# Kernel tuning notes

Measured on AMD Instinct MI355X. Metric: run time of the kernel, lower is better.

The kernel has to match this reference:

```python
"""One layer of a bidirectional hybrid encoder trunk (Hymba-style parallel head groups).

Layer (pre-RMSNorm residual, three sub-layers):
  1. hybrid mixer: h = RMSNorm(x); one combined input projection h @ w_in whose columns are split into
     [RG-LRU x-branch | RG-LRU gate branch | MLA q-latent | MLA kv-latent | MLA shared rope key].
     Group A: bidirectional RG-LRU (forward: causal width-4 depthwise conv + forward scan; backward:
     anti-causal width-4 conv + reverse scan; separate params per direction; directions summed) gated by GeLU.
     Group B: multi-head latent attention (low-rank q / kv, decoupled shared rotary key), QK-norm,
     full bidirectional softmax attention swept over 128-query blocks.
     Each group output is RMS-normalised, concatenated over groups, one output projection.
  2. memory cross-attention: 4 heads from RMSNorm(x) into RMSNorm(mem) (256 tokens), QK-norm, no rotary.
  3. ConvFFN: SwiGLU MLP with a centred width-3 depthwise conv between up-projection and activation.
Inputs: x (BATCH, SEQ, D_MODEL) f32, mem (BATCH, 256, D_MODEL) f32, positions (BATCH, SEQ) int32,
plus per-layer parameters stacked along a leading DEPTH axis. Output: (BATCH, SEQ, D_MODEL).
"""
import jax, jax.numpy as jnp
from jax import lax

D_MODEL = 1024
BATCH = 2
SEQ = 8192
DEPTH = 1

MEM_LEN = 256
EPS = 1e-6
LRU_WIDTH = 512
LRU_BLOCKS = 8
LRU_BLOCK = LRU_WIDTH // LRU_BLOCKS
CONV_WIDTH = 4
LRU_C = 8.0
MLA_HEADS = 8
QK_NOPE = 64
QK_ROPE = 32
QK_HEAD = QK_NOPE + QK_ROPE
V_DIM = 64
Q_LORA = 256
KV_LORA = 128
MLA_WIDTH = MLA_HEADS * V_DIM
ROPE_THETA = 10000.0
Q_BLOCK = 128
MIX_WIDTH = LRU_WIDTH + MLA_WIDTH
OFF_Y = LRU_WIDTH
OFF_CQ = 2 * LRU_WIDTH
OFF_CKV = OFF_CQ + Q_LORA
OFF_KR = OFF_CKV + KV_LORA
IN_COLS = OFF_KR + QK_ROPE
MEM_HEADS = 4
MEM_HEAD_DIM = 128
MEM_WIDTH = MEM_HEADS * MEM_HEAD_DIM
D_FF = 2816
FFN_CONV = 3


def rms_norm(x, g):
    xf = x.astype(jnp.float32)
    y = xf * lax.rsqrt(jnp.mean(xf * xf, axis=-1, keepdims=True) + EPS)
    return (y * g.astype(jnp.float32)).astype(x.dtype)


def depthwise_conv(x, w, b, left, right):
    S = x.shape[1]
    xp = jnp.pad(x, ((0, 0), (left, right), (0, 0)))
    out = xp[:, 0:S] * w[0] + b
    for k in range(1, w.shape[0]):
        out = out + xp[:, k:k + S] * w[k]
    return out


def rope_tables(positions):
    inv = ROPE_THETA ** (-jnp.arange(0, QK_ROPE, 2, dtype=jnp.float32) / QK_ROPE)
    ang = positions.astype(jnp.float32)[..., None] * inv
    return jnp.cos(ang), jnp.sin(ang)


def apply_rope(t, cos, sin):
    half = QK_ROPE // 2
    c = cos[:, :, None, :].astype(t.dtype)
    s = sin[:, :, None, :].astype(t.dtype)
    t1, t2 = t[..., :half], t[..., half:]
    return jnp.concatenate([t1 * c - t2 * s, t1 * s + t2 * c], axis=-1)


def block_diag(x, w):
    B_, S_, _ = x.shape
    xb = x.reshape(B_, S_, LRU_BLOCKS, LRU_BLOCK)
    return jnp.einsum('bsnc,ncd->bsnd', xb, w).reshape(B_, S_, LRU_WIDTH)


def rg_lru(x, w_a, b_a, w_i, b_i, lam, reverse):
    r = jax.nn.sigmoid((block_diag(x, w_a) + b_a).astype(jnp.float32))
    i = jax.nn.sigmoid((block_diag(x, w_i) + b_i).astype(jnp.float32))
    log_a = -LRU_C * r * jax.nn.softplus(-lam.astype(jnp.float32))
    a = jnp.exp(log_a)
    mult = jnp.sqrt(-jnp.expm1(2.0 * log_a))
    b = mult * (i * x.astype(jnp.float32))

    def combine(lhs, rhs):
        a_l, b_l = lhs
        a_r, b_r = rhs
        return a_l * a_r, a_r * b_l + b_r

    _, h = lax.associative_scan(combine, (a, b), reverse=reverse, axis=1)
    return h


def mla_attention(proj, cos, sin, q_a_norm, w_uq, kv_a_norm, w_ukv, q_norm, k_norm):
    B_, S_, _ = proj.shape
    c_q = rms_norm(proj[..., OFF_CQ:OFF_CKV], q_a_norm)
    c_kv = rms_norm(proj[..., OFF_CKV:OFF_KR], kv_a_norm)
    k_rope = proj[..., OFF_KR:IN_COLS]
    q = (c_q @ w_uq).reshape(B_, S_, MLA_HEADS, QK_HEAD)
    kv = (c_kv @ w_ukv).reshape(B_, S_, MLA_HEADS, QK_NOPE + V_DIM)
    k_nope, v = kv[..., :QK_NOPE], kv[..., QK_NOPE:]
    k_rope_h = jnp.broadcast_to(k_rope[:, :, None, :], (B_, S_, MLA_HEADS, QK_ROPE))
    k = jnp.concatenate([k_nope, k_rope_h], axis=-1)
    q = rms_norm(q, q_norm)
    k = rms_norm(k, k_norm)
    q = jnp.concatenate([q[..., :QK_NOPE], apply_rope(q[..., QK_NOPE:], cos, sin)], axis=-1)
    k = jnp.concatenate([k[..., :QK_NOPE], apply_rope(k[..., QK_NOPE:], cos, sin)], axis=-1)
    scale = QK_HEAD ** -0.5
    kh = k.transpose(0, 2, 1, 3)
    vh = v.transpose(0, 2, 1, 3)
    nb = S_ // Q_BLOCK
    qb = q.transpose(0, 2, 1, 3).reshape(B_, MLA_HEADS, nb, Q_BLOCK, QK_HEAD).transpose(2, 0, 1, 3, 4)

    def attend(q_blk):
        s = jnp.einsum('bhqd,bhkd->bhqk', q_blk, kh).astype(jnp.float32) * scale
        p = jax.nn.softmax(s, axis=-1)
        return jnp.einsum('bhqk,bhkd->bhqd', p.astype(vh.dtype), vh)

    o = lax.map(attend, qb)
    return o.transpose(1, 0, 3, 2, 4).reshape(B_, S_, MLA_WIDTH)


def memory_cross_attention(h, mem_n, w_q, w_kv, q_norm, k_norm, w_o):
    B_, S_, _ = h.shape
    M = mem_n.shape[1]
    q = (h @ w_q).reshape(B_, S_, MEM_HEADS, MEM_HEAD_DIM)
    kv = mem_n @ w_kv
    k = kv[..., :MEM_WIDTH].reshape(B_, M, MEM_HEADS, MEM_HEAD_DIM)
    v = kv[..., MEM_WIDTH:].reshape(B_, M, MEM_HEADS, MEM_HEAD_DIM)
    q = rms_norm(q, q_norm)
    k = rms_norm(k, k_norm)
    s = jnp.einsum('bqhd,bkhd->bhqk', q, k).astype(jnp.float32) * (MEM_HEAD_DIM ** -0.5)
    p = jax.nn.softmax(s, axis=-1)
    o = jnp.einsum('bhqk,bkhd->bqhd', p.astype(v.dtype), v).reshape(B_, S_, MEM_WIDTH)
    return o @ w_o


def hybrid_layer(x, mem, cos, sin, attn_norm, w_in, lru_conv_w, lru_conv_b, lru_w_a, lru_b_a,
                 lru_w_i, lru_b_i, lru_lambda, q_a_norm, w_uq, kv_a_norm, w_ukv, mla_q_norm,
                 mla_k_norm, lru_out_norm, mla_out_norm, w_out, mem_attn_norm, mem_norm, w_mem_q,
                 w_mem_kv, mem_q_norm, mem_k_norm, w_mem_o, ffn_norm, w_up, ffn_conv_w, ffn_conv_b,
                 w_down):
    h = rms_norm(x, attn_norm)
    proj = h @ w_in
    xr = proj[..., :OFF_Y]
    yg = proj[..., OFF_Y:OFF_CQ]
    xf = depthwise_conv(xr, lru_conv_w[0], lru_conv_b[0], CONV_WIDTH - 1, 0)
    xb = depthwise_conv(xr, lru_conv_w[1], lru_conv_b[1], 0, CONV_WIDTH - 1)
    hf = rg_lru(xf, lru_w_a[0], lru_b_a[0], lru_w_i[0], lru_b_i[0], lru_lambda[0], False)
    hb = rg_lru(xb, lru_w_a[1], lru_b_a[1], lru_w_i[1], lru_b_i[1], lru_lambda[1], True)
    lru_out = (hf + hb).astype(x.dtype) * jax.nn.gelu(yg)
    mla_out = mla_attention(proj, cos, sin, q_a_norm, w_uq, kv_a_norm, w_ukv, mla_q_norm, mla_k_norm)
    mixed = jnp.concatenate([rms_norm(lru_out, lru_out_norm), rms_norm(mla_out, mla_out_norm)], axis=-1)
    x = x + mixed @ w_out
    x = x + memory_cross_attention(rms_norm(x, mem_attn_norm), rms_norm(mem, mem_norm),
                                   w_mem_q, w_mem_kv, mem_q_norm, mem_k_norm, w_mem_o)
    gu = rms_norm(x, ffn_norm) @ w_up
    gu = depthwise_conv(gu, ffn_conv_w, ffn_conv_b, FFN_CONV // 2, FFN_CONV // 2)
    g, u = gu[..., :D_FF], gu[..., D_FF:]
    x = x + (jax.nn.silu(g) * u) @ w_down
    return x


def setup_inputs(seed: int = 0) -> dict:
    key = jax.random.key(seed)
    ks = iter(jax.random.split(key, 40))
    f32 = jnp.float32

    def w(shape, fan_in):
        return jax.random.normal(next(ks), (DEPTH,) + shape, f32) * (fan_in ** -0.5)

    def gain(shape):
        return 1.0 + 0.05 * jax.random.normal(next(ks), (DEPTH,) + shape, f32)

    def bias(shape):
        return 0.01 * jax.random.normal(next(ks), (DEPTH,) + shape, f32)

    x = jax.random.normal(next(ks), (BATCH, SEQ, D_MODEL), f32)
    mem = jax.random.normal(next(ks), (BATCH, MEM_LEN, D_MODEL), f32)
    positions = jnp.broadcast_to(jnp.arange(SEQ, dtype=jnp.int32)[None, :], (BATCH, SEQ))
    u = jax.random.uniform(next(ks), (DEPTH, 2, LRU_WIDTH), f32, 0.9, 0.999)
    s = u ** (1.0 / LRU_C)
    lru_lambda = jnp.log(s) - jnp.log1p(-s)
    return {
        "x": x,
        "mem": mem,
        "positions": positions,
        "attn_norm": gain((D_MODEL,)),
        "w_in": w((D_MODEL, IN_COLS), D_MODEL),
        "lru_conv_w": w((2, CONV_WIDTH, LRU_WIDTH), CONV_WIDTH),
        "lru_conv_b": bias((2, LRU_WIDTH)),
        "lru_w_a": w((2, LRU_BLOCKS, LRU_BLOCK, LRU_BLOCK), LRU_BLOCK),
        "lru_b_a": bias((2, LRU_WIDTH)),
        "lru_w_i": w((2, LRU_BLOCKS, LRU_BLOCK, LRU_BLOCK), LRU_BLOCK),
        "lru_b_i": bias((2, LRU_WIDTH)),
        "lru_lambda": lru_lambda,
        "q_a_norm": gain((Q_LORA,)),
        "w_uq": w((Q_LORA, MLA_HEADS * QK_HEAD), Q_LORA),
        "kv_a_norm": gain((KV_LORA,)),
        "w_ukv": w((KV_LORA, MLA_HEADS * (QK_NOPE + V_DIM)), KV_LORA),
        "mla_q_norm": gain((QK_HEAD,)),
        "mla_k_norm": gain((QK_HEAD,)),
        "lru_out_norm": gain((LRU_WIDTH,)),
        "mla_out_norm": gain((MLA_WIDTH,)),
        "w_out": w((MIX_WIDTH, D_MODEL), MIX_WIDTH),
        "mem_attn_norm": gain((D_MODEL,)),
        "mem_norm": gain((D_MODEL,)),
        "w_mem_q": w((D_MODEL, MEM_WIDTH), D_MODEL),
        "w_mem_kv": w((D_MODEL, 2 * MEM_WIDTH), D_MODEL),
        "mem_q_norm": gain((MEM_HEAD_DIM,)),
        "mem_k_norm": gain((MEM_HEAD_DIM,)),
        "w_mem_o": w((MEM_WIDTH, D_MODEL), MEM_WIDTH),
        "ffn_norm": gain((D_MODEL,)),
        "w_up": w((D_MODEL, 2 * D_FF), D_MODEL),
        "ffn_conv_w": w((FFN_CONV, 2 * D_FF), FFN_CONV),
        "ffn_conv_b": bias((2 * D_FF,)),
        "w_down": w((D_FF, D_MODEL), D_FF),
    }


def reference(x, mem, positions, attn_norm, w_in, lru_conv_w, lru_conv_b, lru_w_a, lru_b_a,
              lru_w_i, lru_b_i, lru_lambda, q_a_norm, w_uq, kv_a_norm, w_ukv, mla_q_norm,
              mla_k_norm, lru_out_norm, mla_out_norm, w_out, mem_attn_norm, mem_norm, w_mem_q,
              w_mem_kv, mem_q_norm, mem_k_norm, w_mem_o, ffn_norm, w_up, ffn_conv_w, ffn_conv_b,
              w_down):
    cos, sin = rope_tables(positions)
    for l in range(DEPTH):
        x = hybrid_layer(x, mem, cos, sin, attn_norm[l], w_in[l], lru_conv_w[l], lru_conv_b[l],
                         lru_w_a[l], lru_b_a[l], lru_w_i[l], lru_b_i[l], lru_lambda[l],
                         q_a_norm[l], w_uq[l], kv_a_norm[l], w_ukv[l], mla_q_norm[l],
                         mla_k_norm[l], lru_out_norm[l], mla_out_norm[l], w_out[l],
                         mem_attn_norm[l], mem_norm[l], w_mem_q[l], w_mem_kv[l], mem_q_norm[l],
                         mem_k_norm[l], w_mem_o[l], ffn_norm[l], w_up[l], ffn_conv_w[l],
                         ffn_conv_b[l], w_down[l])
    return x
```

## Files before the change

### kernel.hip

```cpp
#include <hip/hip_runtime.h>
#include <hip/hip_cooperative_groups.h>
#include <cstdio>
#include <cstdint>
namespace cg = cooperative_groups;

#ifndef FAST_GEMM
#define FAST_GEMM 1
#endif
#ifndef FAST_ATTN
#define FAST_ATTN 1
#endif

namespace pg8 {
#define PG8_LAS __attribute__((address_space(3)))
typedef unsigned short bf16_t;
typedef short bf16x8 __attribute__((ext_vector_type(8)));
typedef float f32x4 __attribute__((ext_vector_type(4)));
typedef unsigned u32x4 __attribute__((ext_vector_type(4)));
constexpr int BM = 256, BK = 64, HALF = 128, HTB = HALF * BK * 2  , STAGE_BYTES = 8 * HTB, NXCD = 8, WGM = 8;

__host__ __device__ __forceinline__ int lds_byte(int r, int c) { const int st = (r >> 4) * 2 + (c >> 5), rr = r & 15, cc = c & 31, ob = rr * 64 + cc * 2; return st * 1024 + (ob ^ (((ob >> 9) & 1) << 5)); }
__host__ __device__ __forceinline__ void stage_rc(int b, int& R, int& C) { const int st = b / 1024, sb = b % 1024, swz = sb ^ (((sb >> 9) & 1) << 5); R = (st >> 1) * 16 + swz / 64; C = (st & 1) * 32 + (swz % 64) / 2; }
__host__ __device__ __forceinline__ int perm32(int rho) { const int n = rho >> 4, i = rho & 15; return 8 * (i >> 2) + 4 * n + (i & 3); }

// ... 416 lines not shown
#pragma unroll
      for (int d = 0; d < DV; ++d) o[d] = o[d] * al + p * pg8::bf2f(Vh[(long)k * ldv + d]); }
    const float il = 1.0f / l;
#pragma unroll
    for (int d = 0; d < DV; ++d) Ob[(long)tid * ldo + d] = (bf16_t)(cvtpk(o[d] * il, 0.f) & 0xffffu);
  }
  __syncthreads();
}
}

using pg8::bf16_t; using pg8::f32x4; using pg8::u32x4; using pg8::u32x2; using pg8::bf16x8; using pg8::bf2f; using pg8::bflo; using pg8::bfhi; using pg8::cvt_pk_bf16;
#define LAS __attribute__((address_space(3)))
constexpr int NBATCH = 2, SEQ = 8192, T = NBATCH * SEQ, DM = 1024, MEMLEN = 256, TM = NBATCH * MEMLEN;
constexpr int PROJ_LD = 1536, IN_COLS = 1440, DFF = 2816, DFF2 = 5632;
constexpr int NTHR = 512, NWAVES = 8;
constexpr float EPS = 1e-6f;
constexpr size_t MiB = 1u << 20;
constexpr size_t WS_SS = 1 * MiB, WS_WIN = 2 * MiB, WS_WUQ = 5 * MiB, WS_WUKV = 5 * MiB + 512 * 1024, WS_WG = 6 * MiB, WS_WOUT = 7 * MiB, WS_WMQ = 9 * MiB, WS_WMKV = 10 * MiB,
                 WS_WMO = 12 * MiB, WS_WUP = 13 * MiB, WS_WDN = 24 * MiB, WS_MEMN = 30 * MiB, WS_MEMKV = 31 * MiB, WS_XB = 32 * MiB, WS_KN = 32 * MiB, WS_AGG = 56 * MiB,
                 WS_PROJ = 64 * MiB, WS_CQ = 112 * MiB, WS_CKV = 120 * MiB, WS_XC = 124 * MiB, WS_QRAW = 156 * MiB, WS_KVRAW = 180 * MiB, WS_QN = 112 * MiB, WS_MLA = 136 * MiB,
                 WS_AMIX = 156 * MiB, WS_QMEM = 112 * MiB, WS_OMEM = 128 * MiB, WS_GU = 64 * MiB, WS_HID = 152 * MiB, WS_END = 240 * MiB;
constexpr int LDS_BYTES = 147456, LDSCTL_OFF = 131072, MISC_OFF = LDSCTL_OFF + 320;
constexpr size_t WS_BAR = 65536, BAR_ZERO_BYTES = 16384;

struct Args { const void* in[33]; float* out; unsigned char* ws; int ph_lo, ph_hi; };

struct Ctx {
    LAS unsigned char* lds; char* ldsg;
    int tid, lane, wave, bid, G;
};
#define WSP(type, off) ((type*)(args.ws + (off)))

#define XB_TMO      128
#define XB_XCNT(j)  (256  + 64 * (j))
#define XB_XSUB(j)  (1280 + 64 * (j))
#define XB_XGEN(j)  (2304 + 64 * (j))
#define XB_TOP      3328
#define XB_TOPGEN   3392
#define XCD_BAR_WORDS 3456
#define XB_SPIN_CAP (1u << 18)

__device__ __forceinline__ unsigned xb_ld(unsigned* p)              { return __hip_atomic_load(p, __ATOMIC_RELAXED, __HIP_MEMORY_SCOPE_AGENT); }
__device__ __forceinline__ unsigned xb_add(unsigned* p, unsigned v) { return __hip_atomic_fetch_add(p, v, __ATOMIC_RELAXED, __HIP_MEMORY_SCOPE_AGENT); }
__device__ __forceinline__ unsigned xb_xcc_id() { return (unsigned)__builtin_amdgcn_s_getreg((3 << 11) | 20) & 0xFu; }
#define XB_SPIN(cond, bar) do { unsigned _sp = 0; while (cond) { __builtin_amdgcn_s_sleep(1); \
    if ((++_sp & 255u) == 0u) { if (xb_ld(&(bar)[XB_TMO])) break; if (_sp > XB_SPIN_CAP) { atomicAdd(&(bar)[XB_TMO], 1u); break; } } } } while (0)

struct XcdBarrier {
    unsigned* bar; unsigned x;
    volatile LAS unsigned* st;
};

__device__ __forceinline__ XcdBarrier xcd_barrier_post(unsigned* bar, volatile LAS unsigned* st) {
    XcdBarrier b; b.bar = bar; b.x = xb_xcc_id(); b.st = st;
    if (threadIdx.x == 0) (void)xb_add(&bar[XB_XCNT(b.x)], 1u);
    return b;
}
__device__ __forceinline__ void xcd_barrier_complete(unsigned* bar, unsigned x, unsigned& nloc, unsigned& nx) {
    const unsigned G = gridDim.x * gridDim.y * gridDim.z;
    unsigned sum, cnt, mine, sp = 0u;
    for (;;) {
        sum = 0u; cnt = 0u; mine = 0u;
#pragma unroll
        for (unsigned j = 0; j < 16; ++j) { const unsigned c = xb_ld(&bar[XB_XCNT(j)]); sum += c; cnt += (c > 0u) ? 1u : 0u; mine = (j == x) ? c : mine; }
        if (sum == G) break;
        __builtin_amdgcn_s_sleep(1);
        if ((++sp & 255u) == 0u) { if (xb_ld(&bar[XB_TMO])) break; if (sp > XB_SPIN_CAP) { atomicAdd(&bar[XB_TMO], 1u); break; } }
    }
    nloc = mine > 0u ? mine : 1u; nx = cnt > 0u ? cnt : 1u;
}

__device__ __forceinline__ void xcd_barrier(const XcdBarrier& b) {
    asm volatile("s_waitcnt vmcnt(0)" ::: "memory");
    __syncthreads();
    if (threadIdx.x == 0) {
        unsigned* bar = b.bar;
        __builtin_amdgcn_s_waitcnt(0);
        unsigned nloc = b.st[0], nx = b.st[1];
        if (nloc == 0u) { xcd_barrier_complete(bar, b.x, nloc, nx); b.st[0] = nloc; b.st[1] = nx; }
        const unsigned old = xb_add(&bar[XB_XSUB(b.x)], 1u);
        const unsigned gen = old / nloc;
        if (old + 1u == (gen + 1u) * nloc) {
            __builtin_amdgcn_fence(__ATOMIC_RELEASE, "agent");
            asm volatile("s_waitcnt vmcnt(0)" ::: "memory");
            const unsigned og = xb_add(&bar[XB_TOP], 1u);
            const unsigned tg = og / nx;
            if (og + 1u == (tg + 1u) * nx) xb_add(&bar[XB_TOPGEN], 1u);
            else XB_SPIN(xb_ld(&bar[XB_TOPGEN]) == tg, bar);
            __builtin_amdgcn_fence(__ATOMIC_ACQUIRE, "agent");
            xb_add(&bar[XB_XGEN(b.x)], 1u);
            asm volatile("s_waitcnt vmcnt(0)" ::: "memory");
        } else {
            XB_SPIN(xb_ld(&bar[XB_XGEN(b.x)]) == gen, bar);
            __builtin_amdgcn_fence(__ATOMIC_ACQUIRE, "agent");
            asm volatile("s_waitcnt vmcnt(0)" ::: "memory");
        }
    }
    __syncthreads();
}


__device__ __forceinline__ float wave_sum(float v) {
#pragma unroll
    for (int o = 1; o < 64; o <<= 1) v += __shfl_xor(v, o);
    return v;
}
__device__ __forceinline__ u32x4 pack8(const float* v) { u32x4 w; w.x = cvt_pk_bf16(v[0], v[1]); w.y = cvt_pk_bf16(v[2], v[3]); w.z = cvt_pk_bf16(v[4], v[5]); w.w = cvt_pk_bf16(v[6], v[7]); return w; }
__device__ __forceinline__ void unpack8(const u32x4 w, float* v) { v[0] = bflo(w.x); v[1] = bfhi(w.x); v[2] = bflo(w.y); v[3] = bfhi(w.y); v[4] = bflo(w.z); v[5] = bfhi(w.z); v[6] = bflo(w.w); v[7] = bfhi(w.w); }

__device__ __forceinline__ void p0_transpose_item(const float* W, const float* gain, int K, int N, bf16_t* WT, LAS float* scr, int item, int lane) {
    const int nblk = N / 32, kb = item / nblk, nb = item % nblk, k0 = 64 * kb, n0 = 32 * nb;
#pragma unroll 8
    for (int i = 0; i < 32; ++i) { const int kk = 2 * i + (lane >> 5); float v = W[(size_t)(k0 + kk) * N + n0 + (lane & 31)]; if (gain) v *= gain[k0 + kk]; scr[kk * 33 + (lane & 31)] = v; }
    asm volatile("s_waitcnt lgkmcnt(0)" ::: "memory");
    const int cch = lane & 7;
#pragma unroll
    for (int j = 0; j < 4; ++j) { const int n = (lane >> 3) + 8 * j; const LAS float* s = scr + (8 * cch) * 33 + n;
        u32x4 o; o.x = cvt_pk_bf16(s[0 * 33], s[1 * 33]); o.y = cvt_pk_bf16(s[2 * 33], s[3 * 33]); o.z = cvt_pk_bf16(s[4 * 33], s[5 * 33]); o.w = cvt_pk_bf16(s[6 * 33], s[7 * 33]);
        *(u32x4*)(WT + (size_t)(n0 + n) * K + k0 + 8 * cch) = o; }
    asm volatile("s_waitcnt lgkmcnt(0)" ::: "memory");
}
__device__ __forceinline__ void norm_row_1024(const float* xrow, const float* gain, bf16_t* orow, int lane) {
    const f32x4* xr = (const f32x4*)xrow + lane; const f32x4* gr = (const f32x4*)gain + lane;
    f32x4 v[4]; float s = 0.f;
#pragma unroll
    for (int j = 0; j < 4; ++j) { v[j] = xr[64 * j]; s += (v[j][0] * v[j][0] + v[j][1] * v[j][1]) + (v[j][2] * v[j][2] + v[j][3] * v[j][3]); }
    const float rs = 1.0f / sqrtf(wave_sum(s) * (1.0f / 1024.0f) + EPS);
#pragma unroll
    for (int j = 0; j < 4; ++j) { const f32x4 g = gr[64 * j]; u32x2 w; w.x = cvt_pk_bf16(v[j][0] * rs * g[0], v[j][1] * rs * g[1]); w.y = cvt_pk_bf16(v[j][2] * rs * g[2], v[j][3] * rs * g[3]);
        *((u32x2*)orow + lane + 64 * j) = w; }
}
__device__ __forceinline__ void phase0(Ctx& c, const Args& args) {
    LAS float* scr = (LAS float*)(c.lds + c.wave * 16384);
    const int gw = c.bid * NWAVES + c.wave, NGW = c.G * NWAVES;
    constexpr int I_IN = 16 * 45, I_UQ = 4 * 24, I_UKV = 2 * 32, I_OUT = 16 * 32, I_MQ = 16 * 16, I_MKV = 16 * 32, I_MO = 8 * 32, I_UP = 16 * 176, I_DN = 44 * 32;
    constexpr int NITEMS = I_IN + I_UQ + I_UKV + I_OUT + I_MQ + I_MKV + I_MO + I_UP + I_DN;
    for (int it = gw; it < NITEMS; it += NGW) {
        int r = it;
        if (r < I_IN) { p0_transpose_item(((const float*)args.in[4]), nullptr, 1024, IN_COLS, WSP(bf16_t, WS_WIN), scr, r, c.lane); continue; } r -= I_IN;
        if (r < I_UQ) { p0_transpose_item(((const float*)args.in[13]), nullptr, 256, 768, WSP(bf16_t, WS_WUQ), scr, r, c.lane); continue; } r -= I_UQ;
        if (r < I_UKV) { p0_transpose_item(((const float*)args.in[15]), nullptr, 128, 1024, WSP(bf16_t, WS_WUKV), scr, r, c.lane); continue; } r -= I_UKV;
        if (r < I_OUT) { p0_transpose_item(((const float*)args.in[20]), nullptr, 1024, 1024, WSP(bf16_t, WS_WOUT), scr, r, c.lane); continue; } r -= I_OUT;
        if (r < I_MQ) { p0_transpose_item(((const float*)args.in[23]), ((const float*)args.in[21]), 1024, 512, WSP(bf16_t, WS_WMQ), scr, r, c.lane); continue; } r -= I_MQ;
        if (r < I_MKV) { p0_transpose_item(((const float*)args.in[24]), nullptr, 1024, 1024, WSP(bf16_t, WS_WMKV), scr, r, c.lane); continue; } r -= I_MKV;
        if (r < I_MO) { p0_transpose_item(((const float*)args.in[27]), nullptr, 512, 1024, WSP(bf16_t, WS_WMO), scr, r, c.lane); continue; } r -= I_MO;
        if (r < I_UP) { p0_transpose_item(((const float*)args.in[29]), ((const float*)args.in[28]), 1024, DFF2, WSP(bf16_t, WS_WUP), scr, r, c.lane); continue; } r -= I_UP;
        p0_transpose_item(((const float*)args.in[32]), nullptr, DFF, 1024, WSP(bf16_t, WS_WDN), scr, r, c.lane);
    }
    const int gt = c.bid * NTHR + c.tid, NGT = c.G * NTHR;
    for (int i = gt; i < (PROJ_LD - IN_COLS) * 1024 / 8; i += NGT) *((u32x4*)(WSP(bf16_t, WS_WIN) + (size_t)IN_COLS * 1024) + i) = (u32x4){0u, 0u, 0u, 0u};
    for (int i = gt; i < 8 * 256 * 128; i += NGT) {
        const int k = i & 127, n = (i >> 7) & 255, grp = i >> 15, d = grp >> 2, png = grp & 3;
        const int gate = n >> 7, cl = n & 127, blk_n = cl >> 6, dout = cl & 63, blk_k = k >> 6, cin = k & 63;
        float v = 0.f;
        if (blk_n == blk_k) { const float* W = gate ? ((const float*)args.in[9]) : ((const float*)args.in[7]); v = W[((size_t)(d * 8 + png * 2 + blk_n) * 64 + cin) * 64 + dout]; }
        WSP(bf16_t, WS_WG)[i] = (bf16_t)(cvt_pk_bf16(v, 0.f) & 0xffffu);
    }
    for (int i = gt; i < 1024; i += NGT) WSP(float, 0)[i] = -8.0f * log1pf(expf(-((const float*)args.in[11])[i]));
    for (int m = gw; m < T + TM; m += NGW) {
        if (m < T) norm_row_1024(((const float*)args.in[0]) + (size_t)m * DM, ((const float*)args.in[3]), WSP(bf16_t, WS_XB) + (size_t)m * DM, c.lane);
        else norm_row_1024(((const float*)args.in[1]) + (size_t)(m - T) * DM, ((const float*)args.in[22]), WSP(bf16_t, WS_MEMN) + (size_t)(m - T) * DM, c.lane);
    }
}

__device__ __forceinline__ void phase2(Ctx& c, const Args& args) {
    const int gw = c.bid * NWAVES + c.wave, NGW = c.G * NWAVES, lane = c.lane;
    const bf16_t* proj = WSP(bf16_t, WS_PROJ);
    for (int row = gw; row < T + TM; row += NGW) {
        if (row >= T) {
            bf16_t* kp = WSP(bf16_t, WS_MEMKV) + (size_t)(row - T) * 1024 + lane * 8; float v[8]; unpack8(*(const u32x4*)kp, v);
            float s = 0.f;
#pragma unroll
            for (int e = 0; e < 8; ++e) s += v[e] * v[e];
            s += __shfl_xor(s, 1); s += __shfl_xor(s, 2); s += __shfl_xor(s, 4); s += __shfl_xor(s, 8);
            const float rs = 1.0f / sqrtf(s * (1.0f / 128.0f) + EPS);
#pragma unroll
            for (int e = 0; e < 8; ++e) v[e] *= rs * ((const float*)args.in[26])[(lane & 15) * 8 + e];
            *(u32x4*)kp = pack8(v);
            continue;
        }
        const bf16_t* pr = proj + (size_t)row * PROJ_LD;
        {
            const u32x2 w = *(const u32x2*)(pr + 1024 + lane * 4); float v[4] = {bflo(w.x), bfhi(w.x), bflo(w.y), bfhi(w.y)};
            const float rs = 1.0f / sqrtf(wave_sum((v[0] * v[0] + v[1] * v[1]) + (v[2] * v[2] + v[3] * v[3])) * (1.0f / 256.0f) + EPS);
            const f32x4 g = *(const f32x4*)(((const float*)args.in[12]) + lane * 4); u32x2 o; o.x = cvt_pk_bf16(v[0] * rs * g[0], v[1] * rs * g[1]); o.y = cvt_pk_bf16(v[2] * rs * g[2], v[3] * rs * g[3]);
            *(u32x2*)(WSP(bf16_t, WS_CQ) + (size_t)row * 256 + lane * 4) = o;
        }
        {
            const unsigned w = *(const unsigned*)(pr + 1280 + lane * 2); const float v0 = bflo(w), v1 = bfhi(w);
            const float rs = 1.0f / sqrtf(wave_sum(v0 * v0 + v1 * v1) * (1.0f / 128.0f) + EPS);
            *(unsigned*)(WSP(bf16_t, WS_CKV) + (size_t)row * 128 + lane * 2) = cvt_pk_bf16(v0 * rs * ((const float*)args.in[14])[lane * 2], v1 * rs * ((const float*)args.in[14])[lane * 2 + 1]);
        }
        {
            const int t = row & (SEQ - 1), ch = lane * 8;
            float xs[7][8];
#pragma unroll
            for (int dt = -3; dt <= 3; ++dt) { const int tt = t + dt;
                if (tt >= 0 && tt < SEQ) unpack8(*(const u32x4*)(pr + (long)dt * PROJ_LD + ch), xs[dt + 3]);
                else {
#pragma unroll
                    for (int e = 0; e < 8; ++e) xs[dt + 3][e] = 0.f; } }
            float of[8], ob[8];
#pragma unroll
            for (int e = 0; e < 8; ++e) { of[e] = ((const float*)args.in[6])[ch + e]; ob[e] = ((const float*)args.in[6])[512 + ch + e]; }
#pragma unroll
            for (int k = 0; k < 4; ++k)
#pragma unroll
                for (int e = 0; e < 8; ++e) { of[e] += ((const float*)args.in[5])[(0 * 4 + k) * 512 + ch + e] * xs[k][e]; ob[e] += ((const float*)args.in[5])[(1 * 4 + k) * 512 + ch + e] * xs[3 + k][e]; }
            *(u32x4*)(WSP(bf16_t, WS_XC) + (size_t)row * 512 + ch) = pack8(of);
            *(u32x4*)(WSP(bf16_t, WS_XC) + ((size_t)T + row) * 512 + ch) = pack8(ob);
        }
    }
}

__device__ __forceinline__ void phase4(Ctx& c, const Args& args) {
    const int gw = c.bid * NWAVES + c.wave, NGW = c.G * NWAVES, lane = c.lane, h = lane >> 3, sub = lane & 7;
    const bf16_t* proj = WSP(bf16_t, WS_PROJ); const bf16_t* qraw = WSP(bf16_t, WS_QRAW); const bf16_t* kvraw = WSP(bf16_t, WS_KVRAW);
    bf16_t* Qn = WSP(bf16_t, WS_QN); bf16_t* Kn = WSP(bf16_t, WS_KN);
    for (int row = gw; row < T; row += NGW) {
        const float posf = (float)((const int*)args.in[2])[row]; float cs[2], sn[2];
#pragma unroll
        for (int jj = 0; jj < 2; ++jj) { const int j = 2 * sub + jj; const float inv = exp2f(-(float)j * 0.8304820237218406f);
            const float ang = posf * inv; const double rev = (double)ang * 0.15915494309189535; const float fr = (float)(rev - rint(rev));
            cs[jj] = __builtin_amdgcn_cosf(fr); sn[jj] = __builtin_amdgcn_sinf(fr); }
#pragma unroll
        for (int which = 0; which < 2; ++which) {
            const bf16_t* np = which ? kvraw + (size_t)row * 1024 + h * 128 + sub * 8 : qraw + (size_t)row * 768 + h * 96 + sub * 8;
            const bf16_t* rp = which ? proj + (size_t)row * PROJ_LD + 1408 + 2 * sub : qraw + (size_t)row * 768 + h * 96 + 64 + 2 * sub;
            const float* gain = which ? ((const float*)args.in[17]) : ((const float*)args.in[16]);
            float v[8]; unpack8(*(const u32x4*)np, v); const unsigned r1 = *(const unsigned*)rp, r2 = *(const unsigned*)(rp + 16);
            float t1[2] = {bflo(r1), bfhi(r1)}, t2[2] = {bflo(r2), bfhi(r2)};
            float s = (t1[0] * t1[0] + t1[1] * t1[1]) + (t2[0] * t2[0] + t2[1] * t2[1]);
#pragma unroll
            for (int e = 0; e < 8; ++e) s += v[e] * v[e];
            s += __shfl_xor(s, 1); s += __shfl_xor(s, 2); s += __shfl_xor(s, 4);
            const float rs = 1.0f / sqrtf(s * (1.0f / 96.0f) + EPS);
#pragma unroll
            for (int e = 0; e < 8; ++e) v[e] *= rs * gain[sub * 8 + e];
#pragma unroll
            for (int jj = 0; jj < 2; ++jj) { t1[jj] *= rs * gain[64 + 2 * sub + jj]; t2[jj] *= rs * gain[80 + 2 * sub + jj]; }
            float o1[2], o2[2];
#pragma unroll
            for (int jj = 0; jj < 2; ++jj) { o1[jj] = t1[jj] * cs[jj] - t2[jj] * sn[jj]; o2[jj] = t1[jj] * sn[jj] + t2[jj] * cs[jj]; }
            bf16_t* op = (which ? Kn : Qn) + (size_t)row * 768 + h * 96;
            *(u32x4*)(op + sub * 8) = pack8(v);
            *(unsigned*)(op + 64 + 2 * sub) = cvt_pk_bf16(o1[0], o1[1]);
            *(unsigned*)(op + 80 + 2 * sub) = cvt_pk_bf16(o2[0], o2[1]);
        }
    }
    const unsigned* Gt = (const unsigned*)args.out; float2* agg = WSP(float2, WS_AGG);
    for (int it = c.bid; it < 512; it += c.G) {
        const int d = it >> 8, chunk = it & 255; const unsigned* gp = Gt + ((size_t)d * T + (size_t)chunk * 64) * 512 + c.tid;
        float sl = 0.f, bv = 0.f;
#pragma unroll 16
        for (int i = 0; i < 64; ++i) { const int tt = d ? 63 - i : i; const unsigned w = gp[(size_t)tt * 512]; const float la = bflo(w); sl += la; bv = __expf(la) * bv + bfhi(w); }
        agg[(size_t)it * 512 + c.tid] = make_float2(sl, bv);
    }
}

__device__ __forceinline__ float gelu_tanh(float y) { const float u = 0.7978845608028654f * (y + 0.044715f * y * y * y); const float th = 1.0f - 2.0f / (__expf(2.0f * u) + 1.0f); return 0.5f * y * (1.0f + th); }
__device__ __forceinline__ void phase6(Ctx& c, const Args& args) {
    const unsigned* Gt = (const unsigned*)args.out; const float2* agg = WSP(float2, WS_AGG); const bf16_t* proj = WSP(bf16_t, WS_PROJ);
    LAS float* hl = (LAS float*)c.lds;
    bf16_t* amix = WSP(bf16_t, WS_AMIX); const bf16_t* mla = WSP(bf16_t, WS_MLA);
    const int ch = c.tid;
    for (int chunk = c.bid; chunk < 256; chunk += c.G) {
        const int b = chunk >> 7, cc = chunk & 127;
        float cf = 0.f, cb = 0.f;
#pragma unroll 8
        for (int q = 0; q < cc; ++q) { const float2 a = agg[((size_t)b * 128 + q) * 512 + ch]; cf = __expf(a.x) * cf + a.y; }
#pragma unroll 8
        for (int q = 127; q > cc; --q) { const float2 a = agg[((size_t)256 + b * 128 + q) * 512 + ch]; cb = __expf(a.x) * cb + a.y; }
        const size_t row0 = (size_t)chunk * 64;
        { const unsigned* gp = Gt + row0 * 512 + ch; float hcur = cf;
#pragma unroll 16
          for (int i = 0; i < 64; ++i) { const unsigned w = gp[(size_t)i * 512]; hcur = __expf(bflo(w)) * hcur + bfhi(w); hl[i * 512 + ch] = hcur; } }
        { const unsigned* gp = Gt + ((size_t)T + row0) * 512 + ch; const bf16_t* yp = proj + row0 * PROJ_LD + 512 + ch; float hcur = cb;
#pragma unroll 16
          for (int i = 63; i >= 0; --i) { const unsigned w = gp[(size_t)i * 512]; hcur = __expf(bflo(w)) * hcur + bfhi(w); const float y = bf2f(yp[(size_t)i * PROJ_LD]);
              hl[i * 512 + ch] = (hl[i * 512 + ch] + hcur) * gelu_tanh(y); } }
        __syncthreads();
#pragma unroll
        for (int rr = 0; rr < 8; ++rr) { const int r = c.wave * 8 + rr; const size_t row = row0 + r;
            float v[8]; { const LAS f32x4* p = (const LAS f32x4*)(hl + r * 512 + c.lane * 8); const f32x4 a = p[0], bq = p[1]; v[0] = a[0]; v[1] = a[1]; v[2] = a[2]; v[3] = a[3]; v[4] = bq[0]; v[5] = bq[1]; v[6] = bq[2]; v[7] = bq[3]; }
            float s = 0.f;
#pragma unroll
            for (int e = 0; e < 8; ++e) s += v[e] * v[e];
            float rs = 1.0f / sqrtf(wave_sum(s) * (1.0f / 512.0f) + EPS);
#pragma unroll
            for (int e = 0; e < 8; ++e) v[e] *= rs * ((const float*)args.in[18])[c.lane * 8 + e];
            *(u32x4*)(amix + row * 1024 + c.lane * 8) = pack8(v);
            unpack8(*(const u32x4*)(mla + row * 512 + c.lane * 8), v); s = 0.f;
#pragma unroll
            for (int e = 0; e < 8; ++e) s += v[e] * v[e];
            rs = 1.0f / sqrtf(wave_sum(s) * (1.0f / 512.0f) + EPS);
#pragma unroll
            for (int e = 0; e < 8; ++e) v[e] *= rs * ((const float*)args.in[19])[c.lane * 8 + e];
            *(u32x4*)(amix + row * 1024 + 512 + c.lane * 8) = pack8(v);
        }
        __syncthreads();
    }
}

__device__ __forceinline__ void phase12(Ctx& c, const Args& args, int bsel) {
    const bf16_t* gu = WSP(bf16_t, WS_GU); bf16_t* hid = WSP(bf16_t, WS_HID) + (size_t)bsel * SEQ * DFF;
    const int NI = SEQ * (DFF / 8);
    for (int it = c.bid * NTHR + c.tid; it < NI; it += c.G * NTHR) {
        const int t = it / (DFF / 8), j = (it % (DFF / 8)) * 8;
        float g[8], u[8];
#pragma unroll
        for (int e = 0; e < 8; ++e) { g[e] = ((const float*)args.in[31])[j + e]; u[e] = ((const float*)args.in[31])[DFF + j + e]; }
#pragma unroll
        for (int k = 0; k < 3; ++k) { const int tt = t + k - 1; if (tt < 0 || tt >= SEQ) continue;
            float a[8], bq[8]; unpack8(*(const u32x4*)(gu + (size_t)tt * DFF2 + j), a); unpack8(*(const u32x4*)(gu + (size_t)tt * DFF2 + DFF + j), bq);
#pragma unroll
            for (int e = 0; e < 8; ++e) { g[e] += ((const float*)args.in[30])[(size_t)k * DFF2 + j + e] * a[e]; u[e] += ((const float*)args.in[30])[(size_t)k * DFF2 + DFF + j + e] * bq[e]; } }
        float o[8];
#pragma unroll
        for (int e = 0; e < 8; ++e) o[e] = g[e] / (1.0f + __expf(-g[e])) * u[e];
        *(u32x4*)(hid + (size_t)t * DFF + j) = pack8(o);
    }
}

template <class Epi, class Sched> __device__ __forceinline__ void run_gemm(Ctx& c, const pg8::Gemm g, const Sched& S, const Epi& E) {
#if FAST_GEMM
    pg8::gemm_phase<Epi, Sched, true, true>(c.lds, g, S, E);
#else
    pg8::gemm_naive<Epi, Sched>(g, S, E);
#endif
}
__device__ __forceinline__ pg8::Sched2 sched1(Ctx& c, const void* A, const void* B, int nM, int nN, int lda, int ldb) {
    pg8::Sched2 s; s.a = pg8::Job{(const char*)A, (const char*)B, nM, nN}; s.b = pg8::Job{nullptr, nullptr, 0, 0}; s.G = c.G; s.c = c.bid; s.lda = lda; s.ldb = ldb; return s;
}
template <int DQK, int DV, bool QNORM> __device__ __forceinline__ void run_attn(Ctx& c, const bf16_t* Qb, int ldq, const bf16_t* Kh, int ldk, const bf16_t* Vh, int ldv, bf16_t* Ob, int ldo, int seq, float scale, const float* qg) {
#if FAST_ATTN
    att::attn_unit<DQK, DV, QNORM>(Qb, ldq, Kh, ldk, Vh, ldv, Ob, ldo, seq, scale, qg, c.ldsg);
#else
    att::attn_unit_naive<DQK, DV, QNORM>(Qb, ldq, Kh, ldk, Vh, ldv, Ob, ldo, seq, scale, qg, c.ldsg);
#endif
}

__device__ __forceinline__ void ph1(Ctx& c, const Args& args) {
    pg8::Sched2 S; S.a = pg8::Job{(const char*)WSP(bf16_t, WS_XB), (const char*)WSP(bf16_t, WS_WIN), T / 256, PROJ_LD / 256};
    S.b = pg8::Job{(const char*)WSP(bf16_t, WS_MEMN), (const char*)WSP(bf16_t, WS_WMKV), TM / 256, 4}; S.G = c.G; S.c = c.bid; S.lda = 1024; S.ldb = 1024;
    pg8::EpiBf<false> E{WSP(bf16_t, WS_PROJ), PROJ_LD, WSP(bf16_t, WS_MEMKV), 1024, nullptr};
    run_gemm(c, pg8::Gemm{1024, 1024, 1024}, S, E);
}
__device__ __forceinline__ void ph3(Ctx& c, const Args& args) {
    { pg8::Sched2 S = sched1(c, WSP(bf16_t, WS_CQ), WSP(bf16_t, WS_WUQ), T / 256, 3, 256, 256); pg8::EpiBf<false> E{WSP(bf16_t, WS_QRAW), 768, nullptr, 0, nullptr}; run_gemm(c, pg8::Gemm{256, 256, 256}, S, E); }
    { pg8::Sched2 S = sched1(c, WSP(bf16_t, WS_CKV), WSP(bf16_t, WS_WUKV), T / 256, 4, 128, 128); pg8::EpiBf<false> E{WSP(bf16_t, WS_KVRAW), 1024, nullptr, 0, nullptr}; run_gemm(c, pg8::Gemm{128, 128, 128}, S, E); }
    { pg8::GateOrder S{(const char*)WSP(bf16_t, WS_XC), (const char*)WSP(bf16_t, WS_WG), (size_t)T * 512 * 2, c.G, c.bid};
      pg8::EpiGates E{WSP(bf16_t, WS_XC), ((const float*)args.in[8]), ((const float*)args.in[10]), WSP(float, 0), (unsigned*)args.out, T}; run_gemm(c, pg8::Gemm{128, 512, 128}, S, E); }
}
__device__ __forceinline__ void ph5(Ctx& c, const Args& args) {
    for (int L = c.bid; L < 512; L += c.G) { const int bh = (L >> 8) * 8 + (L & 7), qb = (L & 255) >> 3; const int b = bh >> 3, h = bh & 7;
        run_attn<96, 64, false>(c, WSP(bf16_t, WS_QN) + ((size_t)b * SEQ + qb * 256) * 768 + h * 96, 768, WSP(bf16_t, WS_KN) + (size_t)b * SEQ * 768 + h * 96, 768,
                                WSP(bf16_t, WS_KVRAW) + (size_t)b * SEQ * 1024 + h * 128 + 64, 1024, WSP(bf16_t, WS_MLA) + ((size_t)b * SEQ + qb * 256) * 512 + h * 64, 512, SEQ, 0.10206207261596575f, nullptr); }
}
__device__ __forceinline__ void ph7(Ctx& c, const Args& args) {
    pg8::Sched2 S = sched1(c, WSP(bf16_t, WS_AMIX), WSP(bf16_t, WS_WOUT), T / 256, 4, 1024, 1024); pg8::EpiResid<true> E{((const float*)args.in[0]), args.out, WSP(bf16_t, WS_XB), WSP(float, WS_SS)};
    run_gemm(c, pg8::Gemm{1024, 1024, 1024}, S, E);
}
__device__ __forceinline__ void ph8(Ctx& c, const Args& args) {
    pg8::Sched2 S = sched1(c, WSP(bf16_t, WS_XB), WSP(bf16_t, WS_WMQ), T / 256, 2, 1024, 1024); pg8::EpiBf<true> E{WSP(bf16_t, WS_QMEM), 512, nullptr, 0, WSP(float, WS_SS)};
    run_gemm(c, pg8::Gemm{1024, 1024, 1024}, S, E);
}
__device__ __forceinline__ void ph9(Ctx& c, const Args& args) {
    for (int L = c.bid; L < 256; L += c.G) { const int rb = L >> 2, h = L & 3, b = rb >> 5;
        run_attn<128, 128, true>(c, WSP(bf16_t, WS_QMEM) + (size_t)rb * 256 * 512 + h * 128, 512, WSP(bf16_t, WS_MEMKV) + (size_t)b * MEMLEN * 1024 + h * 128, 1024,
                                 WSP(bf16_t, WS_MEMKV) + (size_t)b * MEMLEN * 1024 + 512 + h * 128, 1024, WSP(bf16_t, WS_OMEM) + (size_t)rb * 256 * 512 + h * 128, 512, MEMLEN, 0.08838834764831845f, ((const float*)args.in[25])); }
}
__device__ __forceinline__ void ph10(Ctx& c, const Args& args) {
    pg8::Sched2 S = sched1(c, WSP(bf16_t, WS_OMEM), WSP(bf16_t, WS_WMO), T / 256, 4, 512, 512); pg8::EpiResid<true> E{args.out, args.out, WSP(bf16_t, WS_XB), WSP(float, WS_SS)};
    run_gemm(c, pg8::Gemm{512, 512, 512}, S, E);
}
__device__ __forceinline__ void ph11(Ctx& c, const Args& args, int bsel) {
    pg8::Sched2 S = sched1(c, WSP(bf16_t, WS_XB) + (size_t)bsel * SEQ * 1024, WSP(bf16_t, WS_WUP), SEQ / 256, DFF2 / 256, 1024, 1024);
    pg8::EpiBf<true> E{WSP(bf16_t, WS_GU), DFF2, nullptr, 0, WSP(float, WS_SS) + (size_t)bsel * SEQ * 16};
    run_gemm(c, pg8::Gemm{1024, 1024, 1024}, S, E);
}
__device__ __forceinline__ void ph15(Ctx& c, const Args& args) {
    pg8::Sched2 S = sched1(c, WSP(bf16_t, WS_HID), WSP(bf16_t, WS_WDN), T / 256, 4, DFF, DFF); pg8::EpiResid<false> E{args.out, args.out, nullptr, nullptr};
    run_gemm(c, pg8::Gemm{DFF, DFF, DFF}, S, E);
}

constexpr int N_PHASES = 16;
#ifndef PH_MASK
#define PH_MASK 0xFFFF
#endif
#ifndef DUP_MASK
#define DUP_MASK 0
#endif
#ifndef EXTRA_SYNCS
#define EXTRA_SYNCS 0
#endif
__global__ void __launch_bounds__(NTHR) fwd_kernel(Args args) {
    extern __shared__ __attribute__((aligned(16))) unsigned char lds_raw[];
    cg::grid_group grid = cg::this_grid();
    Ctx c;
    c.lds = (LAS unsigned char*)lds_raw; c.ldsg = (char*)lds_raw;
    c.tid = threadIdx.x; c.lane = c.tid & 63; c.wave = __builtin_amdgcn_readfirstlane(c.tid >> 6); c.bid = blockIdx.x; c.G = gridDim.x;
    for (int u = c.tid; u < (LDS_BYTES - LDSCTL_OFF) / 4; u += NTHR) ((LAS unsigned*)(c.lds + LDSCTL_OFF))[u] = 0u;
    __syncthreads();
    XcdBarrier bar = xcd_barrier_post((unsigned*)(args.ws + WS_BAR), (volatile LAS unsigned*)(c.lds + MISC_OFF) + 8);
    const int lo = args.ph_lo, hi = args.ph_hi;
#define IN(k) (((PH_MASK >> (k)) & 1) && lo <= (k) && (k) < hi)
#define DUPQ(k) (((DUP_MASK >> (k)) & 1) && IN(k))
#define SEAM(k) do { if (IN(k) && IN((k) + 1)) { if ((k) == 0) grid.sync(); else xcd_barrier(bar); } } while (0)
#define PH(k, call) do { if (IN(k)) { call; } if (DUPQ(k)) { grid.sync(); call; } } while (0)
    PH(0, phase0(c, args)); SEAM(0);
#pragma unroll 1
    for (int es_ = 0; es_ < EXTRA_SYNCS; ++es_) grid.sync();
    PH(1, ph1(c, args)); SEAM(1);
    PH(2, phase2(c, args)); SEAM(2);
    PH(3, ph3(c, args)); SEAM(3);
    PH(4, phase4(c, args)); SEAM(4);
    PH(5, ph5(c, args)); SEAM(5);
    PH(6, phase6(c, args)); SEAM(6);
    PH(7, ph7(c, args)); SEAM(7);
    PH(8, ph8(c, args)); SEAM(8);
    PH(9, ph9(c, args)); SEAM(9);
    PH(10, ph10(c, args)); SEAM(10);
    PH(11, ph11(c, args, 0)); SEAM(11);
    PH(12, phase12(c, args, 0)); SEAM(12);
    PH(13, ph11(c, args, 1)); SEAM(13);
    PH(14, phase12(c, args, 1)); SEAM(14);
    PH(15, ph15(c, args));
#undef IN
#undef SEAM
}

#ifndef N_LAUNCHES
#define N_LAUNCHES 1
#endif
extern "C" void kernel_launch(void* const* d_in, const int* in_sizes, int n_in, void* d_out, int out_size, void* d_ws, size_t ws_size, hipStream_t stream) {
    static int grid = 0;
    if (grid == 0) {
        if (n_in != 33 || in_sizes[0] != T * DM || out_size != T * DM || ws_size < WS_END) { fprintf(stderr, "kernel_launch: unexpected shapes (n_in %d, in0 %d, out %d, ws %zu)\n", n_in, n_in > 0 ? in_sizes[0] : -1, out_size, ws_size); grid = -1; return; }
        int dev = 0, cus = 0, per_cu = 0;
        if (hipGetDevice(&dev) != hipSuccess || hipDeviceGetAttribute(&cus, hipDeviceAttributeMultiprocessorCount, dev) != hipSuccess) { grid = -1; return; }
        if (hipFuncSetAttribute((const void*)fwd_kernel, hipFuncAttributeMaxDynamicSharedMemorySize, LDS_BYTES) != hipSuccess) { fprintf(stderr, "kernel_launch: hipFuncSetAttribute failed\n"); grid = -1; return; }
        if (hipOccupancyMaxActiveBlocksPerMultiprocessor(&per_cu, (const void*)fwd_kernel, NTHR, LDS_BYTES) != hipSuccess || per_cu < 1) { fprintf(stderr, "kernel_launch: occupancy query says %d\n", per_cu); per_cu = 1; }
        (void)hipGetLastError();
        if (per_cu > 1) per_cu = 1;
        grid = cus * per_cu;
    }
    if (grid < 0) return;
    if (hipMemsetAsync((char*)d_ws + WS_BAR, 0, BAR_ZERO_BYTES, stream) != hipSuccess) { fprintf(stderr, "kernel_launch: hipMemsetAsync failed\n"); return; }
    Args a{};
    for (int i = 0; i < 33; ++i) a.in[i] = d_in[i];
    a.out = (float*)d_out; a.ws = (unsigned char*)d_ws;
#if N_LAUNCHES == 1
    a.ph_lo = 0; a.ph_hi = N_PHASES;
    void* kargs[] = {&a};
    const hipError_t e = hipLaunchCooperativeKernel((const void*)fwd_kernel, dim3(grid), dim3(NTHR), kargs, LDS_BYTES, stream);
    if (e != hipSuccess) fprintf(stderr, "kernel_launch: cooperative launch failed: %s (grid %d)\n", hipGetErrorString(e), grid);
#else
    for (int p = 0; p < N_PHASES; ++p) { a.ph_lo = p; a.ph_hi = p + 1; hipLaunchKernelGGL(fwd_kernel, dim3(grid), dim3(NTHR), LDS_BYTES, stream, a); }
#endif
}
```

Measured before the change: 1.450 ms.

## Restructure FFN conv+SwiGLU phase as sliding-window per-thread column sweep

The ConvFFN depthwise-conv plus SwiGLU phase now assigns each thread a fixed 8-column slice and sweeps 32-token chunks with a rolling 3-row register window. Each input row is therefore loaded once instead of three times, and the conv weights and biases are loaded once per thread instead of per element. It also uses packed f32x2 math and hardware exp2/rcp intrinsics in place of expf and division. Threads with tid >= DFF/8 idle, which may reduce parallelism, and the approximate rcp/exp2 can change numerics slightly.

```diff
diff --git a/kernel.hip b/kernel.hip
--- a/kernel.hip
+++ b/kernel.hip
@@ -742,23 +742,42 @@
     }
 }
 
+typedef float f32x2 __attribute__((ext_vector_type(2)));
+__device__ __forceinline__ void unpack8v(const u32x4 w, f32x2* v) { v[0] = (f32x2){bflo(w.x), bfhi(w.x)}; v[1] = (f32x2){bflo(w.y), bfhi(w.y)}; v[2] = (f32x2){bflo(w.z), bfhi(w.z)}; v[3] = (f32x2){bflo(w.w), bfhi(w.w)}; }
 __device__ __forceinline__ void phase12(Ctx& c, const Args& args, int bsel) {
-    const bf16_t* gu = WSP(bf16_t, WS_GU); bf16_t* hid = WSP(bf16_t, WS_HID) + (size_t)bsel * SEQ * DFF;
-    const int NI = SEQ * (DFF / 8);
-    for (int it = c.bid * NTHR + c.tid; it < NI; it += c.G * NTHR) {
-        const int t = it / (DFF / 8), j = (it % (DFF / 8)) * 8;
-        float g[8], u[8];
-#pragma unroll
-        for (int e = 0; e < 8; ++e) { g[e] = ((const float*)args.in[31])[j + e]; u[e] = ((const float*)args.in[31])[DFF + j + e]; }
-#pragma unroll
-        for (int k = 0; k < 3; ++k) { const int tt = t + k - 1; if (tt < 0 || tt >= SEQ) continue;
-            float a[8], bq[8]; unpack8(*(const u32x4*)(gu + (size_t)tt * DFF2 + j), a); unpack8(*(const u32x4*)(gu + (size_t)tt * DFF2 + DFF + j), bq);
-#pragma unroll
-            for (int e = 0; e < 8; ++e) { g[e] += ((const float*)args.in[30])[(size_t)k * DFF2 + j + e] * a[e]; u[e] += ((const float*)args.in[30])[(size_t)k * DFF2 + DFF + j + e] * bq[e]; } }
-        float o[8];
-#pragma unroll
-        for (int e = 0; e < 8; ++e) o[e] = g[e] / (1.0f + __expf(-g[e])) * u[e];
-        *(u32x4*)(hid + (size_t)t * DFF + j) = pack8(o);
+    const bf16_t* __restrict__ gu = WSP(bf16_t, WS_GU); bf16_t* __restrict__ hid = WSP(bf16_t, WS_HID) + (size_t)bsel * SEQ * DFF;
+    const float* __restrict__ cw = ((const float*)args.in[30]); const float* __restrict__ cb = ((const float*)args.in[31]);
+    if (c.tid >= DFF / 8) return;
+    const int j = c.tid * 8;
+    f32x2 wg[3][4], wu[3][4], bg[4], bu[4];
+#pragma unroll
+    for (int e = 0; e < 4; ++e) { bg[e] = *(const f32x2*)(cb + j + 2 * e); bu[e] = *(const f32x2*)(cb + DFF + j + 2 * e);
+#pragma unroll
+        for (int k = 0; k < 3; ++k) { wg[k][e] = *(const f32x2*)(cw + (size_t)k * DFF2 + j + 2 * e); wu[k][e] = *(const f32x2*)(cw + (size_t)k * DFF2 + DFF + j + 2 * e); } }
+    for (int chunk = c.bid; chunk < SEQ / 32; chunk += c.G) {
+        const int t0 = chunk * 32;
+        u32x4 rg[4], ru[4];
+        const u32x4 z4 = (u32x4){0u, 0u, 0u, 0u};
+#define P12_LOAD(s, k) do { const int tt_ = t0 - 1 + (s); if (tt_ >= 0 && tt_ < SEQ && (s) < 34) { rg[k] = *(const u32x4*)(gu + (size_t)tt_ * DFF2 + j); ru[k] = *(const u32x4*)(gu + (size_t)tt_ * DFF2 + DFF + j); } else { rg[k] = z4; ru[k] = z4; } } while (0)
+#pragma unroll
+        for (int k = 0; k < 4; ++k) P12_LOAD(k, k);
+        f32x2 wing[3][4], winu[3][4];
+#pragma unroll 1
+        for (int s0 = 0; s0 < 36; s0 += 12) {
+#pragma unroll
+            for (int k = 0; k < 12; ++k) { const int s = s0 + k; constexpr int dummy = 0; (void)dummy;
+                const int sn = k % 3, sq = (k + 2) % 3, sp = (k + 1) % 3;
+                unpack8v(rg[k & 3], wing[sn]); unpack8v(ru[k & 3], winu[sn]);
+                P12_LOAD(s + 4, k & 3);
+                if (s >= 2 && s < 34) { u32x4 o; unsigned ow[4];
+#pragma unroll
+                    for (int e = 0; e < 4; ++e) { const f32x2 G = bg[e] + wg[0][e] * wing[sp][e] + wg[1][e] * wing[sq][e] + wg[2][e] * wing[sn][e]; const f32x2 U = bu[e] + wu[0][e] * winu[sp][e] + wu[1][e] * winu[sq][e] + wu[2][e] * winu[sn][e];
+                        const f32x2 a = G * (-1.4426950408889634f); f32x2 d; d.x = __builtin_amdgcn_exp2f(a.x); d.y = __builtin_amdgcn_exp2f(a.y); d = d + 1.0f;
+                        f32x2 r; r.x = __builtin_amdgcn_rcpf(d.x); r.y = __builtin_amdgcn_rcpf(d.y); const f32x2 h = G * r * U; ow[e] = cvt_pk_bf16(h.x, h.y); }
+                    o.x = ow[0]; o.y = ow[1]; o.z = ow[2]; o.w = ow[3];
+                    *(u32x4*)(hid + (size_t)(t0 + s - 2) * DFF + j) = o; } }
+        }
+#undef P12_LOAD
     }
 }
 
```

Measured after the change: 1.406 ms. 3.0% less time.
